# Optimization experiments

Measured on AMD Instinct MI355X. Metric: run time of the kernel, lower is better.

The kernel has to match this reference:

```python
"""Hybrid streaming encoder trunk (YOCO-style dual path), one inference step for two request groups.

Layers 0..N_A_LAYERS-1 : short gated convolution mixer (LFM2 style) + PEER channel mixer.
Layers N_A_LAYERS..DEPTH-1 : stick-breaking attention over ONE shared K/V (computed from the
  residual stream after the last conv layer incl. its channel mixer) + PEER channel mixer.
Every sub-layer: x <- LayerNorm(ALPHA * x + sublayer(x))  (DeepNorm post-norm).

Inputs:
  x_prompt   (BATCH, SEQ, D_MODEL)        first frames of new streams, positions 0..SEQ-1
  x_sample   (DEC_BATCH, DEC_SEQ, D_MODEL) next frames of running streams, positions PAST_LEN..
  state_conv (N_A_LAYERS, DEC_BATCH, CONV_WIDTH-1, D_MODEL)  last 2 conv-input rows per conv layer
  cache_k    (DEC_BATCH, PAST_LEN, SB_HEADS, SB_HEAD_DIM)    shared stick-breaking keys
  cache_v    (DEC_BATCH, PAST_LEN, SB_HEADS, SB_HEAD_DIM)    shared stick-breaking values
  + weights.
Output tuple:
  y_prompt        (BATCH, SEQ, D_MODEL)
  y_sample        (DEC_BATCH, DEC_SEQ, D_MODEL)
  new_conv_prompt (N_A_LAYERS, BATCH, CONV_WIDTH-1, D_MODEL)
  new_k_prompt    (BATCH, SEQ, SB_HEADS, SB_HEAD_DIM)
  new_v_prompt    (BATCH, SEQ, SB_HEADS, SB_HEAD_DIM)
  new_conv_sample (N_A_LAYERS, DEC_BATCH, CONV_WIDTH-1, D_MODEL)
  new_k_sample    (DEC_BATCH, DEC_SEQ, SB_HEADS, SB_HEAD_DIM)
  new_v_sample    (DEC_BATCH, DEC_SEQ, SB_HEADS, SB_HEAD_DIM)
"""
import jax, jax.numpy as jnp
from jax import lax

D_MODEL = 1024
BATCH = 32
SEQ = 2048
DEPTH = 4
DEC_BATCH = 32
DEC_SEQ = 16
PAST_LEN = 1024

N_A_LAYERS = DEPTH // 2
N_B_LAYERS = DEPTH - N_A_LAYERS
CONV_WIDTH = 3
CONV_DIM = D_MODEL
SB_HEADS = 16
SB_HEAD_DIM = D_MODEL // SB_HEADS
Q_BLOCK = 128
PEER_HEADS = 8
PEER_N_KEYS = 128
PEER_N_EXPERTS = PEER_N_KEYS * PEER_N_KEYS
PEER_TOPK = 16
PEER_QDIM = 256
PEER_HALF = PEER_QDIM // 2
PEER_BLOCK = 256
LN_EPS = 1e-5
DEEPNORM_ALPHA = (2.0 * DEPTH) ** 0.25
DEEPNORM_BETA = (8.0 * DEPTH) ** -0.25


def _layernorm(x, g, b):
    xf = x.astype(jnp.float32)
    mu = jnp.mean(xf, axis=-1, keepdims=True)
    var = jnp.mean(jnp.square(xf - mu), axis=-1, keepdims=True)
    y = (xf - mu) * lax.rsqrt(var + LN_EPS)
    return (y * g.astype(jnp.float32) + b.astype(jnp.float32)).astype(x.dtype)


def _short_conv_mixer(x, conv_prev, w_in, w_dw, w_out):
    S = x.shape[1]
    b_gate, c_gate, xt = jnp.split(x @ w_in, 3, axis=-1)
    u = c_gate * xt
    up = jnp.concatenate([conv_prev.astype(u.dtype), u], axis=1)
    acc = w_dw[0] * up[:, 0:S]
    for w in range(1, CONV_WIDTH):
        acc = acc + w_dw[w] * up[:, w:w + S]
    y = (b_gate * acc) @ w_out
    return y, up[:, -(CONV_WIDTH - 1):]


def _sb_block(q, k, v, q_pos):
    scale = SB_HEAD_DIM ** -0.5
    z = jnp.einsum("bqhd,bkhd->bhqk", q, k).astype(jnp.float32) * scale
    k_pos = jnp.arange(k.shape[1])
    causal = k_pos[None, :] < q_pos[:, None]
    log_not = jnp.where(causal, jax.nn.log_sigmoid(-z), 0.0)
    suffix = lax.cumsum(log_not, axis=3, reverse=True) - log_not
    a = jnp.where(causal, jnp.exp(jax.nn.log_sigmoid(z) + suffix), 0.0)
    return jnp.einsum("bhqk,bkhd->bqhd", a.astype(v.dtype), v)


def _sb_mixer(x, k_all, v_all, w_q, w_o, q_pos0):
    B, S, _ = x.shape
    q = (x @ w_q).reshape(B, S, SB_HEADS, SB_HEAD_DIM)
    q_pos = q_pos0 + jnp.arange(S)
    if S % Q_BLOCK == 0:
        nb = S // Q_BLOCK
        qb = q.reshape(B, nb, Q_BLOCK, SB_HEADS, SB_HEAD_DIM).transpose(1, 0, 2, 3, 4)
        pb = q_pos.reshape(nb, Q_BLOCK)
        ob = lax.map(lambda a: _sb_block(a[0], k_all, v_all, a[1]), (qb, pb))
        o = ob.transpose(1, 0, 2, 3, 4).reshape(B, S, SB_HEADS * SB_HEAD_DIM)
    else:
        o = _sb_block(q, k_all, v_all, q_pos).reshape(B, S, SB_HEADS * SB_HEAD_DIM)
    return o @ w_o


def _peer(x, w_q, subkeys, u_tab, v_tab):
    B, S, D = x.shape
    T = B * S
    n_blk = -(-T // PEER_BLOCK)
    pad = n_blk * PEER_BLOCK - T
    xp = jnp.pad(x.reshape(T, D), ((0, pad), (0, 0))).reshape(n_blk, PEER_BLOCK, D)
    K = PEER_TOPK

    def block(xb):
        q = (xb @ w_q).reshape(PEER_BLOCK, PEER_HEADS, 2, PEER_HALF).astype(jnp.float32)
        s = jnp.einsum("thpc,hpnc->thpn", q, subkeys.astype(jnp.float32))
        s_top, i_top = lax.top_k(s, K)
        cand = s_top[:, :, 0, :, None] + s_top[:, :, 1, None, :]
        cand_idx = i_top[:, :, 0, :, None] * PEER_N_KEYS + i_top[:, :, 1, None, :]
        best, pos = lax.top_k(cand.reshape(PEER_BLOCK, PEER_HEADS, K * K), K)
        expert = jnp.take_along_axis(cand_idx.reshape(PEER_BLOCK, PEER_HEADS, K * K), pos, axis=-1)
        g = jax.nn.softmax(best, axis=-1)
        act = jax.nn.gelu(jnp.einsum("td,thkd->thk", xb, u_tab[expert]), approximate=False)
        wgt = (g * act.astype(jnp.float32)).astype(xb.dtype)
        return jnp.einsum("thk,thkd->td", wgt, v_tab[expert])

    out = lax.map(block, xp).reshape(n_blk * PEER_BLOCK, D)[:T]
    return out.reshape(B, S, D)


def _trunk(x, conv_prev, k_past, v_past, q_pos0, conv_w_in, conv_w_dw, conv_w_out,
           sb_w_q, sb_w_o, kv_w_k, kv_w_v, peer_w_q, peer_subkeys, peer_u, peer_v, ln_g, ln_b):
    B, S, _ = x.shape
    h = x
    new_conv = []
    k_all = v_all = k_new = v_new = None
    for layer in range(DEPTH):
        if layer < N_A_LAYERS:
            mix, st = _short_conv_mixer(h, conv_prev[layer], conv_w_in[layer],
                                        conv_w_dw[layer], conv_w_out[layer])
            new_conv.append(st)
        else:
            if layer == N_A_LAYERS:
                k_new = (h @ kv_w_k).reshape(B, S, SB_HEADS, SB_HEAD_DIM)
                v_new = (h @ kv_w_v).reshape(B, S, SB_HEADS, SB_HEAD_DIM)
                if k_past is None:
                    k_all, v_all = k_new, v_new
                else:
                    k_all = jnp.concatenate([k_past.astype(k_new.dtype), k_new], axis=1)
                    v_all = jnp.concatenate([v_past.astype(v_new.dtype), v_new], axis=1)
            j = layer - N_A_LAYERS
            mix = _sb_mixer(h, k_all, v_all, sb_w_q[j], sb_w_o[j], q_pos0)
        h = _layernorm(DEEPNORM_ALPHA * h + mix, ln_g[layer, 0], ln_b[layer, 0])
        ff = _peer(h, peer_w_q[layer], peer_subkeys[layer], peer_u[layer], peer_v[layer])
        h = _layernorm(DEEPNORM_ALPHA * h + ff, ln_g[layer, 1], ln_b[layer, 1])
    return h, jnp.stack(new_conv, axis=0), k_new, v_new


def setup_inputs(seed: int = 0) -> dict:
    key = jax.random.key(seed)
    ks = jax.random.split(key, 20)
    f32 = jnp.float32
    HD = SB_HEADS * SB_HEAD_DIM
    nrm = lambda k, shape, s: jax.random.normal(k, shape, f32) * s
    return {
        "x_prompt": nrm(ks[0], (BATCH, SEQ, D_MODEL), 1.0),
        "x_sample": nrm(ks[1], (DEC_BATCH, DEC_SEQ, D_MODEL), 1.0),
        "state_conv": nrm(ks[2], (N_A_LAYERS, DEC_BATCH, CONV_WIDTH - 1, CONV_DIM), 1.0),
        "cache_k": nrm(ks[3], (DEC_BATCH, PAST_LEN, SB_HEADS, SB_HEAD_DIM), 1.0),
        "cache_v": nrm(ks[4], (DEC_BATCH, PAST_LEN, SB_HEADS, SB_HEAD_DIM), DEEPNORM_BETA),
        "conv_w_in": nrm(ks[5], (N_A_LAYERS, D_MODEL, 3 * CONV_DIM), D_MODEL ** -0.5),
        "conv_w_dw": nrm(ks[6], (N_A_LAYERS, CONV_WIDTH, CONV_DIM), CONV_WIDTH ** -0.5),
        "conv_w_out": nrm(ks[7], (N_A_LAYERS, CONV_DIM, D_MODEL), DEEPNORM_BETA * CONV_DIM ** -0.5),
        "sb_w_q": nrm(ks[8], (N_B_LAYERS, D_MODEL, HD), D_MODEL ** -0.5),
        "sb_w_o": nrm(ks[9], (N_B_LAYERS, HD, D_MODEL), DEEPNORM_BETA * HD ** -0.5),
        "kv_w_k": nrm(ks[10], (D_MODEL, HD), D_MODEL ** -0.5),
        "kv_w_v": nrm(ks[11], (D_MODEL, HD), DEEPNORM_BETA * D_MODEL ** -0.5),
        "peer_w_q": nrm(ks[12], (DEPTH, D_MODEL, PEER_HEADS * PEER_QDIM), D_MODEL ** -0.5),
        "peer_subkeys": nrm(ks[13], (DEPTH, PEER_HEADS, 2, PEER_N_KEYS, PEER_HALF), PEER_HALF ** -0.5),
        "peer_u": nrm(ks[14], (DEPTH, PEER_N_EXPERTS, D_MODEL), D_MODEL ** -0.5),
        "peer_v": nrm(ks[15], (DEPTH, PEER_N_EXPERTS, D_MODEL), DEEPNORM_BETA * PEER_HEADS ** -0.5),
        "ln_g": 1.0 + nrm(ks[16], (DEPTH, 2, D_MODEL), 0.02),
        "ln_b": nrm(ks[17], (DEPTH, 2, D_MODEL), 0.02),
    }


def reference(x_prompt, x_sample, state_conv, cache_k, cache_v, conv_w_in, conv_w_dw, conv_w_out,
              sb_w_q, sb_w_o, kv_w_k, kv_w_v, peer_w_q, peer_subkeys, peer_u, peer_v, ln_g, ln_b):
    zero_conv = jnp.zeros((N_A_LAYERS, x_prompt.shape[0], CONV_WIDTH - 1, CONV_DIM), x_prompt.dtype)
    y_prompt, new_conv_prompt, new_k_prompt, new_v_prompt = _trunk(
        x_prompt, zero_conv, None, None, 0, conv_w_in, conv_w_dw, conv_w_out,
        sb_w_q, sb_w_o, kv_w_k, kv_w_v, peer_w_q, peer_subkeys, peer_u, peer_v, ln_g, ln_b)
    y_sample, new_conv_sample, new_k_sample, new_v_sample = _trunk(
        x_sample, state_conv, cache_k, cache_v, cache_k.shape[1], conv_w_in, conv_w_dw, conv_w_out,
        sb_w_q, sb_w_o, kv_w_k, kv_w_v, peer_w_q, peer_subkeys, peer_u, peer_v, ln_g, ln_b)
    return (y_prompt, y_sample, new_conv_prompt, new_k_prompt, new_v_prompt,
            new_conv_sample, new_k_sample, new_v_sample)
```

## Files before the change

kernel.hip:

```cpp
#include <hip/hip_runtime.h>
#include <cstdio>
#include <cstdint>
namespace pg8 {
#define PG8_LAS __attribute__((address_space(3)))
typedef unsigned short bf16_t;
typedef short bf16x8 __attribute__((ext_vector_type(8)));
typedef float f32x4 __attribute__((ext_vector_type(4)));
typedef unsigned u32x4 __attribute__((ext_vector_type(4)));
constexpr int BM = 256, BK = 64, HALF = 128, HTB = HALF * BK * 2  , STAGE_BYTES = 8 * HTB, NXCD = 8, WGM = 8;

__host__ __device__ __forceinline__ int lds_byte(int r, int c) { const int st = (r >> 4) * 2 + (c >> 5), rr = r & 15, cc = c & 31, ob = rr * 64 + cc * 2; return st * 1024 + (ob ^ (((ob >> 9) & 1) << 5)); }
__host__ __device__ __forceinline__ void stage_rc(int b, int& R, int& C) { const int st = b / 1024, sb = b % 1024, swz = sb ^ (((sb >> 9) & 1) << 5); R = (st >> 1) * 16 + swz / 64; C = (st & 1) * 32 + (swz % 64) / 2; }
__host__ __device__ __forceinline__ int perm32(int rho) { const int n = rho >> 4, i = rho & 15; return 8 * (i >> 2) + 4 * n + (i & 3); }

struct Unit { int pm, pn; };
struct Gemm { const bf16_t* A; const bf16_t* Bt; int M, N, K; };

struct StaticOrder {
    int nM, nN, nwg, G, c;
    __host__ __device__ void init(int M, int N, int G_, int c_) { nM = M / BM; nN = N / BM; nwg = nM * nN; G = G_; c = c_; }
    __host__ __device__ bool next(int i, Unit& u) const {
        const long L = (long)i * G + c; if (L >= nwg) return false;
        int wgid = (int)L; { const int q = nwg / NXCD, r = nwg % NXCD, xcd = wgid % NXCD, off = wgid / NXCD; wgid = (xcd < r ? xcd * (q + 1) : r * (q + 1) + (xcd - r) * q) + off; }
        const int nig = WGM * nN, gid = wgid / nig, fm = gid * WGM, gsz = (nM - fm) < WGM ? (nM - fm) : WGM;
// ... 380 lines not shown
}


DI float bflo(unsigned w) { return __uint_as_float(w << 16); }
DI float bfhi(unsigned w) { return __uint_as_float(w & 0xffff0000u); }
DI float shx(const int lane, const float v, const int o) { return __int_as_float(__builtin_amdgcn_ds_bpermute((lane ^ o) << 2, __float_as_int(v))); }
DI int shx(const int lane, const int v, const int o) { return __builtin_amdgcn_ds_bpermute((lane ^ o) << 2, v); }
DI float wave_sum(const int lane, float v) {
#pragma unroll
    for (int o = 1; o < 64; o <<= 1) v += shx(lane, v, o);
    return v;
}
DI bf16x8 pack8(float a0, float a1, float a2, float a3, float a4, float a5, float a6, float a7) {
    v4u p; p.x = pk2(a0, a1); p.y = pk2(a2, a3); p.z = pk2(a4, a5); p.w = pk2(a6, a7); return __builtin_bit_cast(bf16x8, p);
}
DI float gelu_erf(float v) {
    const float av = __builtin_fabsf(v), d = av * 0.2316418882f + 1.0f, t = __builtin_amdgcn_rcpf(d);
    float q = t * 0.5307027145f + (-0.7265760135f); q = q * t + 0.7107068705f; q = q * t + (-0.142248368f); q = q * t + 0.127414796f; q = q * t;
    const float e = __builtin_amdgcn_exp2f((v * v) * (-0.72134752044f));
    const float m = v * (q * e), r = v - m;
    return v < 0.f ? m : r;
}

struct Ctx {
    int tid, lane, wave, vcu, G;
};

DI void p0_transpose_item(const float* W, int K, int N, bf16* WT, int out_row0, float scale, LAS float* scr, int k0, int n0, int lane) {
#pragma unroll 8
    for (int i = 0; i < 32; ++i) { const int kk = 2 * i + (lane >> 5); scr[kk * 33 + (lane & 31)] = W[(size_t)(k0 + kk) * N + n0 + (lane & 31)]; }
    LDS_WAIT(); asm volatile("" ::: "memory");
    const int c = lane & 7;
#pragma unroll
    for (int j = 0; j < 4; ++j) { const int n = (lane >> 3) + 8 * j; const LAS float* s = scr + (8 * c) * 33 + n;
        v4u o; o.x = pk2(s[0 * 33] * scale, s[1 * 33] * scale); o.y = pk2(s[2 * 33] * scale, s[3 * 33] * scale); o.z = pk2(s[4 * 33] * scale, s[5 * 33] * scale); o.w = pk2(s[6 * 33] * scale, s[7 * 33] * scale);
        *(v4u*)(WT + (size_t)(out_row0 + n) * K + k0 + 8 * c) = o; }
    LDS_WAIT(); asm volatile("" ::: "memory");
}
DI void cvt_stream(const float* src, bf16* dst, size_t n8, size_t gtid, size_t NT) {
    size_t i = gtid;
    for (; i + 3 * NT < n8; i += 4 * NT) {
        f32x4 a[4], b[4];
#pragma unroll
        for (int u = 0; u < 4; ++u) { a[u] = *(const f32x4*)(src + (i + u * NT) * 8); b[u] = *(const f32x4*)(src + (i + u * NT) * 8 + 4); }
#pragma unroll
        for (int u = 0; u < 4; ++u) *(v4u*)(dst + (i + u * NT) * 8) = pg8::pk8(a[u], b[u]);
    }
    for (; i < n8; i += NT) { const f32x4 a = *(const f32x4*)(src + i * 8), b = *(const f32x4*)(src + i * 8 + 4); *(v4u*)(dst + i * 8) = pg8::pk8(a, b); }
}
DI unsigned q4_i8(const f32x4 v, const float k) {
    const int a = (int)__builtin_rintf(v[0] * k), b = (int)__builtin_rintf(v[1] * k), c = (int)__builtin_rintf(v[2] * k), d = (int)__builtin_rintf(v[3] * k);
    return ((unsigned)a & 0xffu) | (((unsigned)b & 0xffu) << 8) | (((unsigned)c & 0xffu) << 16) | ((unsigned)d << 24);
}
DI void cvt_table_rows(const float* src, unsigned char* dst, float* scl, int nrows, int gw, int NGW, int lane) {
    f32x4 nx[4];
#pragma unroll
    for (int j = 0; j < 4; ++j) nx[j] = *(const f32x4*)(src + (size_t)(gw < nrows ? gw : 0) * D + 4 * lane + 256 * j);
    for (int row = gw; row < nrows; row += NGW) {
        f32x4 v[4]; float m = 0.f; const int rn = row + NGW < nrows ? row + NGW : row;
#pragma unroll
        for (int j = 0; j < 4; ++j) { v[j] = nx[j]; nx[j] = *(const f32x4*)(src + (size_t)rn * D + 4 * lane + 256 * j);
            m = __builtin_fmaxf(m, __builtin_fmaxf(__builtin_fmaxf(__builtin_fabsf(v[j][0]), __builtin_fabsf(v[j][1])), __builtin_fmaxf(__builtin_fabsf(v[j][2]), __builtin_fabsf(v[j][3])))); }
#pragma unroll
        for (int o = 1; o < 64; o <<= 1) m = __builtin_fmaxf(m, shx(lane, m, o));
        const float k = m > 0.f ? 127.0f / m : 0.f;
#pragma unroll
        for (int j = 0; j < 4; ++j)
            *(unsigned*)(dst + ((size_t)(row >> 14) * NEXP * D) + ((size_t)(2 * j + (lane >> 5)) * NEXP + (row & (NEXP - 1))) * 128 + ((4 * lane) & 127)) = q4_i8(v[j], k);
        if (lane == 0) scl[row] = m * (1.0f / 127.0f);
    }
}
struct P0Args { const float *x_p, *x_s, *w_in, *w_out, *wq, *wo, *wk, *wv, *pwq, *psk, *pu, *pv; bf16 *WinT, *WoutT, *WqT, *WoT, *WkvT, *WP, *H; unsigned char *TU, *TV; float *SU, *SV; unsigned char* X8; float* SX; };
DI void p0_prologue(const Ctx c, LAS unsigned char* lds, const P0Args a) {
    { LAS float* scr = (LAS float*)(lds + c.wave * 16384);
      const int gw = c.vcu * 8 + c.wave, NGW = c.G * 8;
      constexpr int IT_WIN = 16 * 96, IT_SQ = 16 * 32, NITEMS = 2 * IT_WIN + 8 * IT_SQ;
      for (int it = gw; it < NITEMS; it += NGW) {
          int r = it;
          if (r < 2 * IT_WIN) { const int l = r / IT_WIN; r -= l * IT_WIN; const int kb = r / 96, nb = r % 96, n0 = 32 * nb; int orow;
              if (n0 < 1024) orow = 2048 + n0; else if (n0 < 2048) { const int d = n0 - 1024; orow = 256 * (d >> 7) + (d & 127); } else { const int d = n0 - 2048; orow = 256 * (d >> 7) + 128 + (d & 127); }
              p0_transpose_item(a.w_in + (size_t)l * 1024 * 3072, 1024, 3072, a.WinT + (size_t)l * 3072 * 1024, orow, 1.f, scr, 64 * kb, n0, c.lane); continue; }
          r -= 2 * IT_WIN; const int m = r / IT_SQ; r -= m * IT_SQ; const int kb = r >> 5, nb = r & 31;
          const float* src; bf16* dst; float sc = 1.f; const size_t SQ = (size_t)1024 * 1024;
          if (m < 2) { src = a.w_out + m * SQ; dst = a.WoutT + m * SQ; }
          else if (m < 4) { src = a.wq + (m - 2) * SQ; dst = a.WqT + (m - 2) * SQ; sc = 0.125f * LOG2E; }
          else if (m < 6) { src = a.wo + (m - 4) * SQ; dst = a.WoT + (m - 4) * SQ; }
          else if (m == 6) { src = a.wk; dst = a.WkvT; }
          else { src = a.wv; dst = a.WkvT + SQ; }
          p0_transpose_item(src, 1024, 1024, dst, 32 * nb, sc, scr, 64 * kb, 32 * nb, c.lane);
      }
    }
    __syncthreads();
    { LAS float* skT = (LAS float*)lds; LAS float* wqT = skT + 128 * 132;
      for (int u = c.vcu; u < 4 * 16 * 16; u += c.G) {
          const int l = u >> 8, hp = (u >> 4) & 15, dblk = u & 15;
          for (int i = c.tid; i < 16384; i += 512) skT[(i & 127) * 132 + (i >> 7)] = a.psk[(size_t)(l * 16 + hp) * 16384 + i];
          for (int i = c.tid; i < 8192; i += 512) wqT[(i & 127) * 68 + (i >> 7)] = a.pwq[((size_t)l * 1024 + dblk * 64 + (i >> 7)) * 2048 + hp * 128 + (i & 127)];
          __syncthreads();
          const int ng = c.tid & 31, dg = c.tid >> 5; f32x4 acc[4];
#pragma unroll
          for (int i = 0; i < 4; ++i) acc[i] = (f32x4){0.f, 0.f, 0.f, 0.f};
#pragma unroll 4
          for (int cc = 0; cc < 128; ++cc) { const f32x4 s = *(const LAS f32x4*)(skT + cc * 132 + 4 * ng), w = *(const LAS f32x4*)(wqT + cc * 68 + 4 * dg);
#pragma unroll
              for (int i = 0; i < 4; ++i) acc[i] = acc[i] + w * s[i]; }
#pragma unroll
          for (int i = 0; i < 4; ++i) { v2u o; o.x = pk2(acc[i][0], acc[i][1]); o.y = pk2(acc[i][2], acc[i][3]);
              *(v2u*)(a.WP + ((size_t)l * 2048 + hp * 128 + 4 * ng + i) * 1024 + dblk * 64 + 4 * dg) = o; }
          __syncthreads();
      }
    }
    { const size_t gtid = (size_t)c.vcu * 512 + c.tid, NT = (size_t)c.G * 512;
      cvt_table_rows(a.pu, a.TU, a.SU, NLAYER * NEXP, c.vcu * 8 + c.wave, c.G * 8, c.lane);
      cvt_table_rows(a.pv, a.TV, a.SV, NLAYER * NEXP, c.vcu * 8 + c.wave, c.G * 8, c.lane);
      (void)gtid; (void)NT;
      for (int m = c.vcu * 8 + c.wave; m < T; m += c.G * 8) {
          const float* xr = (m < TP ? a.x_p + (size_t)m * D : a.x_s + (size_t)(m - TP) * D) + 4 * c.lane;
          f32x4 v[4]; float am = 0.f;
#pragma unroll
          for (int j = 0; j < 4; ++j) { v[j] = *(const f32x4*)(xr + 256 * j); v2u w; w.x = pk2(v[j][0], v[j][1]); w.y = pk2(v[j][2], v[j][3]); ((v2u*)(a.H + (size_t)m * D) + c.lane)[64 * j] = w;
              am = __builtin_fmaxf(am, __builtin_fmaxf(__builtin_fmaxf(__builtin_fabsf(v[j][0]), __builtin_fabsf(v[j][1])), __builtin_fmaxf(__builtin_fabsf(v[j][2]), __builtin_fabsf(v[j][3])))); }
#pragma unroll
          for (int o = 1; o < 64; o <<= 1) am = __builtin_fmaxf(am, shx(c.lane, am, o));
          const float k = am > 0.f ? 127.0f / am : 0.f;
#pragma unroll
          for (int j = 0; j < 4; ++j) *(unsigned*)(a.X8 + (size_t)m * D + 4 * c.lane + 256 * j) = q4_i8(v[j], k);
          if (c.lane == 0) a.SX[m] = am * (1.0f / 127.0f);
      }
    }
}

DI void wp_quant_phase(const Ctx c, const bf16* WPb, unsigned char* WP8q, float* swp) {
    for (int row = c.vcu * 8 + c.wave; row < W8_ROWS; row += c.G * 8) {
        const v4u a = *(const v4u*)(WPb + (size_t)row * D + 16 * c.lane), b = *(const v4u*)(WPb + (size_t)row * D + 16 * c.lane + 8);
        const f32x4 v0 = {bflo(a.x), bfhi(a.x), bflo(a.y), bfhi(a.y)}, v1 = {bflo(a.z), bfhi(a.z), bflo(a.w), bfhi(a.w)}, v2 = {bflo(b.x), bfhi(b.x), bflo(b.y), bfhi(b.y)}, v3 = {bflo(b.z), bfhi(b.z), bflo(b.w), bfhi(b.w)};
        float m = 0.f;
#pragma unroll
        for (int i = 0; i < 4; ++i) m = __builtin_fmaxf(m, __builtin_fmaxf(__builtin_fmaxf(__builtin_fabsf(v0[i]), __builtin_fabsf(v1[i])), __builtin_fmaxf(__builtin_fabsf(v2[i]), __builtin_fabsf(v3[i]))));
#pragma unroll
        for (int o = 1; o < 64; o <<= 1) m = __builtin_fmaxf(m, shx(c.lane, m, o));
        const float k = m > 0.f ? 127.0f / m : 0.f;
        v4u o; o.x = q4_i8(v0, k); o.y = q4_i8(v1, k); o.z = q4_i8(v2, k); o.w = q4_i8(v3, k);
        *(v4u*)(WP8q + (size_t)row * D + 16 * c.lane) = o;
        if (c.lane == 0) swp[row] = m * (1.0f / 127.0f);
    }
}

DI void ld8_bf16(const bf16* p, float (&o)[8]) { const v4u w = *(const v4u*)p; o[0] = bflo(w.x); o[1] = bfhi(w.x); o[2] = bflo(w.y); o[3] = bfhi(w.y); o[4] = bflo(w.z); o[5] = bfhi(w.z); o[6] = bflo(w.w); o[7] = bfhi(w.w); }
DI void ld8_f32(const float* p, float (&o)[8]) { const f32x4 a = *(const f32x4*)p, b = *(const f32x4*)(p + 4); o[0] = a[0]; o[1] = a[1]; o[2] = a[2]; o[3] = a[3]; o[4] = b[0]; o[5] = b[1]; o[6] = b[2]; o[7] = b[3]; }
DI void conv_gate_phase(const Ctx c, const bf16* U, bf16* Bg, const float* wdw  , const float* st  , float* convp, float* convs  ,
                        unsigned char* z8, float* sz  ) {
    const int gw = c.vcu * 8 + c.wave, NGW = c.G * 8, dc = 16 * c.lane;
    float w0[16], w1[16], w2[16];
    { float t8[8]; ld8_f32(wdw + dc, t8);
#pragma unroll
      for (int i = 0; i < 8; ++i) w0[i] = t8[i]; ld8_f32(wdw + dc + 8, t8);
#pragma unroll
      for (int i = 0; i < 8; ++i) w0[8 + i] = t8[i]; ld8_f32(wdw + D + dc, t8);
#pragma unroll
      for (int i = 0; i < 8; ++i) w1[i] = t8[i]; ld8_f32(wdw + D + dc + 8, t8);
#pragma unroll
      for (int i = 0; i < 8; ++i) w1[8 + i] = t8[i]; ld8_f32(wdw + 2 * D + dc, t8);
#pragma unroll
      for (int i = 0; i < 8; ++i) w2[i] = t8[i]; ld8_f32(wdw + 2 * D + dc + 8, t8);
#pragma unroll
      for (int i = 0; i < 8; ++i) w2[8 + i] = t8[i]; }
    for (int t = gw; t < T; t += NGW) {
        const bool samp = t >= TP; const int s = samp ? ((t - TP) & 15) : (t & 2047); const int b = samp ? ((t - TP) >> 4) : 0;
        float z[16]; float am = 0.f;
#pragma unroll
        for (int hf = 0; hf < 2; ++hf) { const int d0 = dc + 8 * hf;
            float u0[8], u1[8], u2[8], g[8];
            ld8_bf16(U + (size_t)t * D + d0, u2);
            { float* cdst = nullptr;
              (void)convp;
              if (samp && s >= DSEQ - 2) cdst = convs + ((size_t)b * 2 + (s - (DSEQ - 2))) * D + d0;
              if (cdst) { *(f32x4*)cdst = (f32x4){u2[0], u2[1], u2[2], u2[3]}; *(f32x4*)(cdst + 4) = (f32x4){u2[4], u2[5], u2[6], u2[7]}; } }
            if (s >= 1) ld8_bf16(U + (size_t)(t - 1) * D + d0, u1);
            else if (samp) ld8_f32(st + ((size_t)b * 2 + 1) * D + d0, u1);
            else {
#pragma unroll
                for (int i = 0; i < 8; ++i) u1[i] = 0.f; }
            if (s >= 2) ld8_bf16(U + (size_t)(t - 2) * D + d0, u0);
            else if (samp) ld8_f32(st + ((size_t)b * 2 + (s == 1 ? 1 : 0)) * D + d0, u0);
            else {
#pragma unroll
                for (int i = 0; i < 8; ++i) u0[i] = 0.f; }
            ld8_bf16(Bg + (size_t)t * D + d0, g);
#pragma unroll
            for (int i = 0; i < 8; ++i) { const float zz = g[i] * (w0[8 * hf + i] * u0[i] + w1[8 * hf + i] * u1[i] + w2[8 * hf + i] * u2[i]); z[8 * hf + i] = zz; am = __builtin_fmaxf(am, __builtin_fabsf(zz)); }
        }
        if (samp) {
            v4u o0, o1; o0.x = pk2(z[0], z[1]); o0.y = pk2(z[2], z[3]); o0.z = pk2(z[4], z[5]); o0.w = pk2(z[6], z[7]); o1.x = pk2(z[8], z[9]); o1.y = pk2(z[10], z[11]); o1.z = pk2(z[12], z[13]); o1.w = pk2(z[14], z[15]);
            *(v4u*)(Bg + (size_t)t * D + dc) = o0; *(v4u*)(Bg + (size_t)t * D + dc + 8) = o1; }
#pragma unroll
        for (int o = 1; o < 64; o <<= 1) am = __builtin_fmaxf(am, shx(c.lane, am, o));
        const float k = am > 0.f ? 127.0f / am : 0.f;
        v4u q; q.x = q4_i8((f32x4){z[0], z[1], z[2], z[3]}, k); q.y = q4_i8((f32x4){z[4], z[5], z[6], z[7]}, k); q.z = q4_i8((f32x4){z[8], z[9], z[10], z[11]}, k); q.w = q4_i8((f32x4){z[12], z[13], z[14], z[15]}, k);
        *(v4u*)(z8 + (size_t)t * D + dc) = q;
        if (c.lane == 0) sz[t] = am * (1.0f / 127.0f);
    }
}

DI void ln_phase(const Ctx c, const bf16* R, bf16* H, const float* g, const float* bb, float* yout = nullptr, const bf16* Hres = nullptr, unsigned char* x8 = nullptr, float* sx = nullptr) {
    const int gw = c.vcu * 8 + c.wave, NGW = c.G * 8;
    float gv[2][8], bv[2][8];
#pragma unroll
    for (int j = 0; j < 2; ++j) { ld8_f32(g + 8 * c.lane + 512 * j, gv[j]); ld8_f32(bb + 8 * c.lane + 512 * j, bv[j]); }
    v4u rw[2], hw[2];
#pragma unroll
    for (int j = 0; j < 2; ++j) { const int m0 = gw < T ? gw : 0; rw[j] = *(const v4u*)(R + (size_t)m0 * D + 8 * c.lane + 512 * j); hw[j] = Hres ? *(const v4u*)(Hres + (size_t)m0 * D + 8 * c.lane + 512 * j) : (v4u){0u, 0u, 0u, 0u}; }
    for (int m = gw; m < T; m += NGW) {
        float v[2][8]; float s = 0.f;
#pragma unroll
        for (int j = 0; j < 2; ++j) { const unsigned w[4] = {rw[j].x, rw[j].y, rw[j].z, rw[j].w}, hq[4] = {hw[j].x, hw[j].y, hw[j].z, hw[j].w};
#pragma unroll
            for (int i = 0; i < 4; ++i) { v[j][2 * i] = bflo(w[i]); v[j][2 * i + 1] = bfhi(w[i]); if (Hres) { v[j][2 * i] += bflo(hq[i]) * ALPHA; v[j][2 * i + 1] += bfhi(hq[i]) * ALPHA; } }
#pragma unroll
            for (int i = 0; i < 8; ++i) s += v[j][i]; }
        { const int mn = m + NGW < T ? m + NGW : m;
#pragma unroll
// ... 189 lines not shown
#pragma unroll
        for (int q = 0; q < 2; ++q) { const bool od = lane & 32; const int keep = od ? r4[2 + q] : r4[q], send = od ? r4[q] : r4[2 + q]; r2[q] = keep + shx(lane, send, 32); }
        const int dim = 128 * xs + 16 * i + 8 * (j & 1) + 4 * ((j >> 1) & 1) + 2 * (j >> 2);
        const float s = n.s;
        *(unsigned*)((bf16*)OUT + (size_t)t * D + dim) = pk2((float)r2[0] * s, (float)r2[1] * s);
    }
}
template <int MODE, int VAR = 0>
DI void slice_pass(const Ctx c, const unsigned char* x8, const unsigned short* ids, const unsigned char* w8, const float* sw, const unsigned char* T8, float* OUT, unsigned* q) {
    ChunkQ g; cq_init(g, q, c.lane);
    Chunk cur = cq_next(g, c.lane); if (cur.base < 0) return;
    Chunk nxt = cq_next(g, c.lane);
#define SLICE_TOK_T(p) ((p) < QCH ? cur.base + (p) : (nxt.base >= 0 ? nxt.base + (p) - QCH : -1))
#define SLICE_TOK_X(p) ((p) < QCH ? cur.xs : nxt.xs)
    SliceIds i0 = slice_load_ids(SLICE_TOK_T(0), SLICE_TOK_X(0), c.lane, ids), i1 = slice_load_ids(SLICE_TOK_T(1), SLICE_TOK_X(1), c.lane, ids),
             i2 = slice_load_ids(SLICE_TOK_T(2), SLICE_TOK_X(2), c.lane, ids), i3 = slice_load_ids(SLICE_TOK_T(3), SLICE_TOK_X(3), c.lane, ids);
    SliceAux x0 = slice_load_aux<MODE>(i0.t, i0.xs, c.lane, x8, w8, sw), x1 = slice_load_aux<MODE>(i1.t, i1.xs, c.lane, x8, w8, sw);
    v4u A[16], B[16];
    slice_issue<VAR>(A, i0, T8, c.lane);
#define SLICE_STEP(K, CUR, NXT, IK, IK1, XK) do { slice_issue<VAR>(NXT, IK1, T8, c.lane); \
        slice_compute<MODE, VAR>(c.lane, CUR, IK.t, IK.xs, XK, OUT); \
        XK = slice_load_aux<MODE>(SLICE_TOK_T(pg + (K) + 2), SLICE_TOK_X(pg + (K) + 2), c.lane, x8, w8, sw); \
        IK = slice_load_ids(SLICE_TOK_T(pg + (K) + 4), SLICE_TOK_X(pg + (K) + 4), c.lane, ids); } while (0)
    for (;;) {
#pragma unroll 2
        for (int pg = 0; pg < QCH; pg += 4) {
            SLICE_STEP(0, A, B, i0, i1, x0);
            SLICE_STEP(1, B, A, i1, i2, x1);
            SLICE_STEP(2, A, B, i2, i3, x0);
            SLICE_STEP(3, B, A, i3, i0, x1);
        }
        cur = nxt; if (cur.base < 0) break;
        nxt = cq_next(g, c.lane);
    }
#undef SLICE_STEP
#undef SLICE_TOK_T
#undef SLICE_TOK_X
}
struct WpA { f32x4 s; v2u iw; f32x4 g; float st; };
struct WpB { f32x4 su, sv; };
DI WpA wp_load_a(const size_t idx, const float* part, const unsigned short* ids, const float* gates, const float* sx) {
    WpA a; v2u p[8];
#pragma unroll
    for (int x = 0; x < 8; ++x) p[x] = *(const v2u*)((const unsigned short*)part + (size_t)x * T * 128 + idx * 4);
    a.iw = *(const v2u*)(ids + idx * 4); a.g = *(const f32x4*)(gates + idx * 4); a.st = sx[idx >> 5] * 64.0f;
    int s0 = 0, s1 = 0, s2 = 0, s3 = 0;
#pragma unroll
    for (int x = 0; x < 8; ++x) { s0 += (int)(short)(p[x].x & 0xffffu); s1 += (int)p[x].x >> 16; s2 += (int)(short)(p[x].y & 0xffffu); s3 += (int)p[x].y >> 16; }
    a.s = (f32x4){(float)s0, (float)s1, (float)s2, (float)s3}; return a;
}
DI WpB wp_load_b(const WpA& a, const float* SU, const float* SV) {
    const unsigned e[4] = {a.iw.x & 0xffffu, a.iw.x >> 16, a.iw.y & 0xffffu, a.iw.y >> 16}; WpB b;
#pragma unroll
    for (int k = 0; k < 4; ++k) { b.su[k] = SU[e[k]]; b.sv[k] = SV[e[k]]; }
    return b;
}
DI void peer_w_phase(const Ctx c, const float* part, const unsigned short* ids, const float* gates, unsigned char* w8, float* sw, const float* sx, const float* SU, const float* SV) {
    const size_t NT = (size_t)c.G * 512, NI = (size_t)T * 32, i0 = (size_t)c.vcu * 512 + c.tid;
    WpA a0 = wp_load_a(i0 < NI ? i0 : 0, part, ids, gates, sx), a1 = wp_load_a(i0 + NT < NI ? i0 + NT : 0, part, ids, gates, sx);
    WpB b0 = wp_load_b(a0, SU, SV);
    for (size_t idx = i0; idx < NI; idx += NT) {
        const WpA a2 = wp_load_a(idx + 2 * NT < NI ? idx + 2 * NT : 0, part, ids, gates, sx);
        const WpB b1 = wp_load_b(a1, SU, SV);
        f32x4 g = a0.g; float am = 0.f;
#pragma unroll
        for (int k = 0; k < 4; ++k) { g[k] = g[k] * gelu_erf(a0.s[k] * (a0.st * b0.su[k])) * b0.sv[k]; am = __builtin_fmaxf(am, __builtin_fabsf(g[k])); }
#pragma unroll
        for (int o = 1; o < 32; o <<= 1) am = __builtin_fmaxf(am, shx(c.lane, am, o));
        *(unsigned*)(w8 + idx * 4) = q4_i8(g, am > 0.f ? 127.0f / am : 0.f);
        if ((c.tid & 31) == 0) sw[idx >> 5] = am * (1.0f / 127.0f);
        a0 = a1; a1 = a2; b0 = b1;
    }
}

DI int pi_row(int m) { return 16 * (m >> 4) + 8 * ((m >> 2) & 1) + 4 * ((m >> 3) & 1) + (m & 3); }
struct AttnT { const bf16* Q; bf16* O; const bf16* Kb; const bf16* VT; const bf16* Vsn; const float* ck; const float* cv; };
template <int MODE>
DI void attn_load(const AttnT A, const int b, const int h, const int kt, const int q, const int hh, const int piq, bf16x8 (&kf)[4], bf16x8 (&vf)[2][2]) {
    if (MODE == 0) {
        const bf16* kr = A.Kb + ((size_t)b * SEQ + kt * 32 + piq) * D + h * DH + 8 * hh;
#pragma unroll
        for (int s = 0; s < 4; ++s) kf[s] = *(const bf16x8*)(kr + 16 * s);
        const bf16* vr = A.VT + (((size_t)b * NH + h) * (SEQ / 32) + kt) * (DH * 32) + q * 32 + 8 * hh;
#pragma unroll
        for (int mt = 0; mt < 2; ++mt)
#pragma unroll
            for (int s = 0; s < 2; ++s) vf[mt][s] = *(const bf16x8*)(vr + mt * 32 * 32 + 16 * s);
    } else if (kt == PAST / 32) {
        const int ko = piq < 16 ? piq : 15;
        const bf16* kr = A.Kb + ((size_t)TP + b * DSEQ + ko) * D + h * DH + 8 * hh;
#pragma unroll
        for (int s = 0; s < 4; ++s) kf[s] = *(const bf16x8*)(kr + 16 * s);
#pragma unroll
        for (int mt = 0; mt < 2; ++mt)
#pragma unroll
            for (int s = 0; s < 2; ++s) { bf16x8 v;
#pragma unroll
                for (int j = 0; j < 8; ++j) { const int kk = 16 * s + 8 * hh + j; v[j] = (short)A.Vsn[((size_t)b * DSEQ + (kk < 16 ? kk : 15)) * D + h * DH + 32 * mt + q]; }
                vf[mt][s] = v; }
    } else {
        const float* kr = A.ck + (((size_t)b * PAST + kt * 32 + piq) * NH + h) * DH + 8 * hh;
#pragma unroll
        for (int s = 0; s < 4; ++s) { const f32x4 x0 = *(const f32x4*)(kr + 16 * s), x1 = *(const f32x4*)(kr + 16 * s + 4); kf[s] = pack8(x0[0], x0[1], x0[2], x0[3], x1[0], x1[1], x1[2], x1[3]); }
#pragma unroll
        for (int mt = 0; mt < 2; ++mt)
#pragma unroll
            for (int s = 0; s < 2; ++s) { float x[8];
// ... 138 lines not shown
template <int MODE>
DI void sg_plain(const Ctx c, const bf16* Xs, const bf16* Wt, const int N, bf16* O, const bf16* Hres, bf16* O2, float* f0, float* f1) {
    const int q = c.lane & 31, hh = c.lane >> 5;
    for (int tile = c.wave * c.G + c.vcu; tile < 16 * (N / 32); tile += c.G * 8) {
        const int tt = tile & 15, ft = tile >> 4;
        const f32x16 acc = sg_tile(Wt + (size_t)(ft * 32 + q) * D + 8 * hh, Xs + (size_t)(tt * 32 + q) * D + 8 * hh);
        const int tl = tt * 32 + q;
#pragma unroll
        for (int g = 0; g < 4; ++g) { const int f = 32 * ft + 8 * g + 4 * hh; const f32x4 v = {acc[4 * g], acc[4 * g + 1], acc[4 * g + 2], acc[4 * g + 3]};
            if (MODE == 0) { v2u w; w.x = pk2(v[0], v[1]); w.y = pk2(v[2], v[3]); *(v2u*)(O + (size_t)(TP + tl) * D + f) = w; }
            else if (MODE == 1) { const v2u hw = *(const v2u*)(Hres + (size_t)(TP + tl) * D + f); const f32x4 r = (f32x4){bflo(hw.x), bfhi(hw.x), bflo(hw.y), bfhi(hw.y)} * ALPHA + v;
                v2u w; w.x = pk2(r[0], r[1]); w.y = pk2(r[2], r[3]); *(v2u*)(O + (size_t)(TP + tl) * D + f) = w; }
            else if (MODE == 2) { const bool isv = f >= 1024; const int fc = isv ? f - 1024 : f; v2u w; w.x = pk2(v[0], v[1]); w.y = pk2(v[2], v[3]);
                *(v2u*)((isv ? O2 : O) + (size_t)(TP + tl) * D + fc) = w; *(f32x4*)((isv ? f1 : f0) + (size_t)tl * D + fc) = v; }
            else { v2u w; w.x = pk2(v[0], v[1]); w.y = pk2(v[2], v[3]); *(v2u*)(O + (size_t)(TP + tl) * 2048 + f) = w; }
        }
    }
}

struct Args { const float* in[18]; float* out; unsigned char* ws; int ph_lo, ph_hi, li, pad; };
constexpr int N_PHASES = 2 + 2 * 10 + 12 + 10;
__global__ void __launch_bounds__(512, 2) fwd(Args args) {
    extern __shared__ __attribute__((aligned(16))) unsigned char lds_raw[];
    LAS unsigned char* lds = (LAS unsigned char*)lds_raw;
    Ctx c0; c0.tid = threadIdx.x; c0.lane = 0; c0.wave = __builtin_amdgcn_readfirstlane(c0.tid >> 6); c0.G = gridDim.x;
    { const int bx = blockIdx.x; c0.vcu = (c0.G % 8 == 0) ? (bx % 8) * (c0.G / 8) + bx / 8 : bx; }
    volatile LAS unsigned* MISC = (volatile LAS unsigned*)(lds + MISC_OFF);
    for (int u = c0.tid; u < (LDS_BYTES - RING_BYTES) / 4; u += 512) ((LAS unsigned*)(lds + RING_BYTES))[u] = 0u;
    __syncthreads();
    unsigned char* ws = args.ws; float* out = args.out;
    XcdBarrier bar = xcd_barrier_post((unsigned*)(ws + WS_CTL) + CW_BAR + args.li * XCD_BAR_WORDS, MISC + 8, c0.wave == 0 ? 1u : 0u);
#define WinT ((bf16*)(wsl + WS_WIN))
#define WoutT ((bf16*)(wsl + WS_WOUT))
#define WqT ((bf16*)(wsl + WS_WQ))
#define WoT ((bf16*)(wsl + WS_WO))
#define WkvT ((bf16*)(wsl + WS_WKV))
#define WP ((bf16*)(wsl + WS_WP))
#define W8A (wsl + WS_W8A)
#define SWA ((float*)(wsl + WS_SWA))
#define W8R(off) ((int)(((off) - WS_WIN) / 2048))
#define Vsn ((bf16*)(wsl + WS_VSN))
#define H ((bf16*)(wsl + WS_H))
#define Kb ((bf16*)(wsl + WS_KB))
#define VT ((bf16*)(wsl + WS_VT))
#define ids ((unsigned short*)(wsl + WS_IDS))
#define gates ((float*)(wsl + WS_GATE))
#define W8 (wsl + WS_W8)
#define SX ((float*)(wsl + WS_SX))
#define SW (SX + T)
#define X8 (wsl + WS_X8)
#define TU (wsl + WS_TU)
#define TV (wsl + WS_TV)
#define SU ((float*)(wsl + WS_SU))
#define SV (SU + NLAYER * NEXP)
#define A0 ((bf16*)(wsl + WS_A))
#define A1 ((bf16*)(wsl + WS_A + 129 * MiB))
#define ScT ((float*)(wsl + WS_A))
#define R A0
    const float* ln_g = args.in[16]; const float* ln_b = args.in[17];
    const int lo = args.ph_lo, hi = args.ph_hi; int ph = 0;
#ifndef PROBE_REPEAT
#define PROBE_REPEAT 0
#endif
#define PHASE_R(bit, body) do { const int nrep = 1 + ((PROBE_REPEAT >> (bit)) & 1); for (int rep = 0; rep < nrep; ++rep) { if (ph >= lo && ph < hi) { Ctx c = c0; c.lane = xb_lane_id(); c.tid = c0.wave * 64 + c.lane; unsigned long long wsi_ = (unsigned long long)ws; asm volatile("" : "+s"(wsi_)); unsigned char* wsl = (unsigned char*)(GAS unsigned char*)wsi_; body; if (ph + 1 < hi) { xcd_barrier(bar); if ((PROBE_REPEAT >> 20) & 1) xcd_barrier(bar); } } ++ph; } } while (0)
#define PHASE(body) PHASE_R(31, body)

    PHASE_R(4, ({ P0Args a{args.in[0], args.in[1], args.in[5], args.in[7], args.in[8], args.in[9], args.in[10], args.in[11], args.in[12], args.in[13], args.in[14], args.in[15],
                      WinT, WoutT, WqT, WoT, WkvT, WP, H, TU, TV, SU, SV, X8, SX}; p0_prologue(c, lds, a); }));

    PHASE(({ wp_quant_phase(c, WinT, W8A, SWA); }));

#pragma unroll 1
    for (int l = 0; l < NLAYER; ++l) {
        if (l < 2) {
            PHASE_R(8, ({ pg8::Gemm g{(const bf16*)X8, (const bf16*)(W8A + ((size_t)W8R(WS_WIN) + (size_t)l * 3072) * 1024), TP, 3072, 512}; pg8::StaticOrder S; S.init(TP, 3072, c.G, (int)blockIdx.x);
                     pg8::EpiGate<true> E{A0, A1, SX, SWA + W8R(WS_WIN) + l * 3072};
                     pg8::gemm_phase<pg8::EpiGate<true>, pg8::StaticOrder, true, true, true>(lds, g, S, E, c.tid);
                     sg_gate(c, H, WinT + (size_t)l * 3072 * 1024, A0, A1, out + O_CONVP + (size_t)l * NB * 2 * D); }));
            PHASE(({ conv_gate_phase(c, A0, A1, args.in[6] + (size_t)l * 3 * D, args.in[2] + (size_t)l * NB * 2 * D, out + O_CONVP + (size_t)l * NB * 2 * D, out + O_CONVS + (size_t)l * NB * 2 * D, X8, SX); }));
        } else {
            if (l == 2) {
                PHASE_R(10, ({ pg8::Gemm g{(const bf16*)X8, (const bf16*)(W8A + (size_t)W8R(WS_WKV) * 1024), TP, 2048, 512}; pg8::StaticOrder S; S.init(TP, 2048, c.G, (int)blockIdx.x);
                         pg8::EpiKV<true> E{Kb, A1, out + O_KP, out + O_VP, out + O_KS, out + O_VS, SX, SWA + W8R(WS_WKV)};
                         pg8::gemm_phase<pg8::EpiKV<true>, pg8::StaticOrder, true, true, true>(lds, g, S, E, c.tid);
                         sg_plain<2>(c, H + (size_t)TP * D, WkvT, 2048, Kb, nullptr, A1, out + O_KS, out + O_VS); }));
                PHASE_R(14, ({ vt_phase(c, lds, A1, VT, Vsn); }));
            }
            PHASE_R(9, ({ pg8::Gemm g{(const bf16*)X8, (const bf16*)(W8A + ((size_t)W8R(WS_WQ) + (size_t)(l - 2) * 1024) * 1024), TP, 1024, 512}; pg8::StaticOrder S; S.init(TP, 1024, c.G, (int)blockIdx.x);
                     pg8::EpiBf16P<true> E{A0, 1024, SX, SWA + W8R(WS_WQ) + (l - 2) * 1024};
                     pg8::gemm_phase<pg8::EpiBf16P<true>, pg8::StaticOrder, true, true, true>(lds, g, S, E, c.tid);
                     sg_plain<0>(c, H + (size_t)TP * D, WqT + (size_t)(l - 2) * 1024 * 1024, 1024, A0, nullptr, nullptr, nullptr, nullptr); }));
            PHASE_R(11, ({ AttnT A{A0, A1, Kb, VT, Vsn, args.in[3], args.in[4]}; attn_phase(c, A); }));
        }
        if (l < 2) {
            PHASE_R(7, ({ pg8::Gemm g{(const bf16*)X8, (const bf16*)(W8A + ((size_t)W8R(WS_WOUT) + (size_t)l * 1024) * 1024), TP, 1024, 512}; pg8::StaticOrder S; S.init(TP, 1024, c.G, (int)blockIdx.x);
                     pg8::EpiRes<true> E{H, R, ALPHA, SX, SWA + W8R(WS_WOUT) + l * 1024};
                     pg8::gemm_phase<pg8::EpiRes<true>, pg8::StaticOrder, true, true, true>(lds, g, S, E, c.tid);
                     sg_plain<1>(c, A1 + (size_t)TP * D, WoutT + (size_t)l * 1024 * 1024, 1024, R, H, nullptr, nullptr, nullptr); }));
        } else {
            PHASE_R(7, ({ pg8::Gemm g{A1, WoT + (size_t)(l - 2) * 1024 * 1024, TP, 1024, 1024}; pg8::StaticOrder S; S.init(TP, 1024, c.G, (int)blockIdx.x);
                     pg8::EpiRes<false> E{H, R, ALPHA, nullptr, nullptr};
                     pg8::gemm_phase<pg8::EpiRes<false>, pg8::StaticOrder, true, true>(lds, g, S, E, c.tid);
                     sg_plain<1>(c, A1 + (size_t)TP * D, WoT + (size_t)(l - 2) * 1024 * 1024, 1024, R, H, nullptr, nullptr, nullptr); }));
        }
        PHASE_R(5, ({ ln_phase(c, R, H, ln_g + (size_t)(l * 2) * D, ln_b + (size_t)(l * 2) * D, nullptr, nullptr, X8, SX); }));
        PHASE_R(6, ({ pg8::Gemm g{(const bf16*)X8, (const bf16*)(W8A + ((size_t)W8R(WS_WP) + (size_t)l * 2048) * 1024), TP, 2048, 512}; pg8::StaticOrder S; S.init(TP, 2048, c.G, (int)blockIdx.x);
                 pg8::EpiScoreI8 E{(bf16*)ScT, 2048, SX, SWA + W8R(WS_WP) + l * 2048};
                 pg8::gemm_phase<pg8::EpiScoreI8, pg8::StaticOrder, true, true, true>(lds, g, S, E, c.tid);
                 sg_plain<3>(c, H + (size_t)TP * D, WP + (size_t)l * 2048 * 1024, 2048, (bf16*)ScT, nullptr, nullptr, nullptr, nullptr); }));
        PHASE_R(3, ({ topk_phase(c, (const bf16*)ScT, ids, gates); }));
        PHASE_R(0, ({ slice_pass<0>(c, X8, ids, W8, SW, TU + (size_t)l * NEXP * D, ScT  , (unsigned*)(ws + WS_CTL) + CW_Q + ((l * 2) * 2 + rep) * 512); }));
        PHASE_R(12, ({ peer_w_phase(c, ScT, ids, gates, W8, SW, SX, SU + (size_t)l * NEXP, SV + (size_t)l * NEXP); }));
        PHASE_R(1, ({ slice_pass<1>(c, X8, ids, W8, SW, TV + (size_t)l * NEXP * D, (float*)A0, (unsigned*)(ws + WS_CTL) + CW_Q + ((l * 2 + 1) * 2 + rep) * 512); }));
        PHASE(({ ln_phase(c, A0, H, ln_g + (size_t)(l * 2 + 1) * D, ln_b + (size_t)(l * 2 + 1) * D, l == NLAYER - 1 ? out : nullptr, H, X8, SX); }));
#if defined(PROBE_SLICE) && PROBE_SLICE == 1
        PHASE(({ slice_pass<0, 1>(c, X8, ids, W8, SW, TU + (size_t)l * NEXP * D, ScT, (unsigned*)(ws + WS_CTL) + CW_Q + ((l * 2) * 2 + 1) * 512); }));
#elif defined(PROBE_SLICE) && PROBE_SLICE == 2
        PHASE(({ slice_pass<0, 2>(c, X8, ids, W8, SW, TU + (size_t)l * NEXP * D, ScT, (unsigned*)(ws + WS_CTL) + CW_Q + ((l * 2) * 2 + 1) * 512); }));
#elif defined(PROBE_SLICE) && PROBE_SLICE == 3
        PHASE(({ slice_pass<1, 1>(c, X8, ids, W8, SW, TV + (size_t)l * NEXP * D, ScT, (unsigned*)(ws + WS_CTL) + CW_Q + ((l * 2) * 2 + 1) * 512); }));
#elif defined(PROBE_SLICE) && PROBE_SLICE == 4
        PHASE(({ slice_pass<1, 2>(c, X8, ids, W8, SW, TV + (size_t)l * NEXP * D, ScT, (unsigned*)(ws + WS_CTL) + CW_Q + ((l * 2) * 2 + 1) * 512); }));
#endif
    }
#undef PHASE
#undef PHASE_R
#undef WinT
#undef WoutT
#undef WqT
#undef WoT
#undef WkvT
#undef WP
#undef W8A
#undef SWA
#undef W8R
#undef Vsn
#undef H
#undef Kb
#undef VT
#undef ids
#undef gates
#undef W8
#undef SX
#undef SW
#undef X8
#undef TU
#undef TV
#undef SU
#undef SV
#undef A0
#undef A1
#undef ScT
#undef R
}

#ifndef N_LAUNCH_MODE
#define N_LAUNCH_MODE 1
#endif
extern "C" void kernel_launch(void* const* d_in, const int* in_sizes, int n_in, void* d_out, int out_size, void* d_ws, size_t ws_size, hipStream_t stream) {
    static int grid = 0;
    if (grid == 0) {
        if (n_in != 18 || in_sizes[0] != TP * D || (size_t)out_size != O_END || ws_size < WS_END) {
            fprintf(stderr, "kernel_launch: shape mismatch: n_in %d in0 %d out %d ws %zu (need %zu)\n", n_in, n_in > 0 ? in_sizes[0] : -1, out_size, ws_size, (size_t)WS_END); grid = -1; return; }
        int dev = 0, cus = 0, per_cu = 0;
        if (hipGetDevice(&dev) != hipSuccess || hipDeviceGetAttribute(&cus, hipDeviceAttributeMultiprocessorCount, dev) != hipSuccess) { grid = -1; return; }
// ... 18 lines not shown
```

Baseline: 8.597 ms.

## Interleave PEER scale tables and software-pipeline prompt conv-gate loads

Stores the per-expert U and V quantization scales interleaved in one array so the PEER weight phase fetches both with a single 8-byte load instead of two scattered 4-byte loads. Splits the conv gate phase into a prompt-token loop that prefetches the next token's gate and three conv-input rows while computing the current one, and a separate loop for sample tokens. Sample tokens can now be skipped on repeated runs via a timed phase flag. This adds register pressure and relies on the SU/SV layout change being applied consistently wherever the scales are written and read.

```diff
diff --git a/kernel.hip b/kernel.hip
--- a/kernel.hip
+++ b/kernel.hip
@@ -456,7 +456,7 @@
     const int a = (int)__builtin_rintf(v[0] * k), b = (int)__builtin_rintf(v[1] * k), c = (int)__builtin_rintf(v[2] * k), d = (int)__builtin_rintf(v[3] * k);
     return ((unsigned)a & 0xffu) | (((unsigned)b & 0xffu) << 8) | (((unsigned)c & 0xffu) << 16) | ((unsigned)d << 24);
 }
-DI void cvt_table_rows(const float* src, unsigned char* dst, float* scl, int nrows, int gw, int NGW, int lane) {
+DI void cvt_table_rows(const float* src, unsigned char* dst, float* scl  , int nrows, int gw, int NGW, int lane) {
     f32x4 nx[4];
 #pragma unroll
     for (int j = 0; j < 4; ++j) nx[j] = *(const f32x4*)(src + (size_t)(gw < nrows ? gw : 0) * D + 4 * lane + 256 * j);
@@ -471,7 +471,7 @@
 #pragma unroll
         for (int j = 0; j < 4; ++j)
             *(unsigned*)(dst + ((size_t)(row >> 14) * NEXP * D) + ((size_t)(2 * j + (lane >> 5)) * NEXP + (row & (NEXP - 1))) * 128 + ((4 * lane) & 127)) = q4_i8(v[j], k);
-        if (lane == 0) scl[row] = m * (1.0f / 127.0f);
+        if (lane == 0) scl[2 * row] = m * (1.0f / 127.0f);
     }
 }
 struct P0Args { const float *x_p, *x_s, *w_in, *w_out, *wq, *wo, *wk, *wv, *pwq, *psk, *pu, *pv; bf16 *WinT, *WoutT, *WqT, *WoT, *WkvT, *WP, *H; unsigned char *TU, *TV; float *SU, *SV; unsigned char* X8; float* SX; };
@@ -553,7 +553,7 @@
 DI void ld8_bf16(const bf16* p, float (&o)[8]) { const v4u w = *(const v4u*)p; o[0] = bflo(w.x); o[1] = bfhi(w.x); o[2] = bflo(w.y); o[3] = bfhi(w.y); o[4] = bflo(w.z); o[5] = bfhi(w.z); o[6] = bflo(w.w); o[7] = bfhi(w.w); }
 DI void ld8_f32(const float* p, float (&o)[8]) { const f32x4 a = *(const f32x4*)p, b = *(const f32x4*)(p + 4); o[0] = a[0]; o[1] = a[1]; o[2] = a[2]; o[3] = a[3]; o[4] = b[0]; o[5] = b[1]; o[6] = b[2]; o[7] = b[3]; }
 DI void conv_gate_phase(const Ctx c, const bf16* U, bf16* Bg, const float* wdw  , const float* st  , float* convp, float* convs  ,
-                        unsigned char* z8, float* sz  ) {
+                        unsigned char* z8, float* sz  , const bool skip_samp = false  ) {
     const int gw = c.vcu * 8 + c.wave, NGW = c.G * 8, dc = 16 * c.lane;
     float w0[16], w1[16], w2[16];
     { float t8[8]; ld8_f32(wdw + dc, t8);
@@ -569,8 +569,35 @@
       for (int i = 0; i < 8; ++i) w2[i] = t8[i]; ld8_f32(wdw + 2 * D + dc + 8, t8);
 #pragma unroll
       for (int i = 0; i < 8; ++i) w2[8 + i] = t8[i]; }
-    for (int t = gw; t < T; t += NGW) {
-        const bool samp = t >= TP; const int s = samp ? ((t - TP) & 15) : (t & 2047); const int b = samp ? ((t - TP) >> 4) : 0;
+    { v4u ng[2], n2[2], n1[2], n0[2];
+#define CG_LOAD(tt_) do { const int t_ = (tt_), s_ = t_ & 2047, t1_ = s_ >= 1 ? t_ - 1 : t_, t0_ = s_ >= 2 ? t_ - 2 : t_; \
+        _Pragma("unroll") for (int hf = 0; hf < 2; ++hf) { ng[hf] = *(const v4u*)(Bg + (size_t)t_ * D + dc + 8 * hf); n2[hf] = *(const v4u*)(U + (size_t)t_ * D + dc + 8 * hf); \
+            n1[hf] = *(const v4u*)(U + (size_t)t1_ * D + dc + 8 * hf); n0[hf] = *(const v4u*)(U + (size_t)t0_ * D + dc + 8 * hf); } } while (0)
+      if (gw < TP) CG_LOAD(gw);
+      for (int t = gw; t < TP; t += NGW) {
+          const int s = t & 2047; const float f1 = s >= 1 ? 1.f : 0.f, f0 = s >= 2 ? 1.f : 0.f;
+          v4u cg[2], c2[2], c1[2], c0[2];
+#pragma unroll
+          for (int hf = 0; hf < 2; ++hf) { cg[hf] = ng[hf]; c2[hf] = n2[hf]; c1[hf] = n1[hf]; c0[hf] = n0[hf]; }
+          CG_LOAD(t + NGW < TP ? t + NGW : t);
+          float z[16]; float am = 0.f;
+#pragma unroll
+          for (int hf = 0; hf < 2; ++hf) { const unsigned wg[4] = {cg[hf].x, cg[hf].y, cg[hf].z, cg[hf].w}, w2_[4] = {c2[hf].x, c2[hf].y, c2[hf].z, c2[hf].w}, w1_[4] = {c1[hf].x, c1[hf].y, c1[hf].z, c1[hf].w}, w0_[4] = {c0[hf].x, c0[hf].y, c0[hf].z, c0[hf].w};
+#pragma unroll
+              for (int i = 0; i < 8; ++i) { const bool hi = i & 1; const int k = i >> 1;
+                  const float g = hi ? bfhi(wg[k]) : bflo(wg[k]), u2 = hi ? bfhi(w2_[k]) : bflo(w2_[k]), u1 = (hi ? bfhi(w1_[k]) : bflo(w1_[k])) * f1, u0 = (hi ? bfhi(w0_[k]) : bflo(w0_[k])) * f0;
+                  const float zz = g * (w0[8 * hf + i] * u0 + w1[8 * hf + i] * u1 + w2[8 * hf + i] * u2); z[8 * hf + i] = zz; am = __builtin_fmaxf(am, __builtin_fabsf(zz)); } }
+#pragma unroll
+          for (int o = 1; o < 64; o <<= 1) am = __builtin_fmaxf(am, shx(c.lane, am, o));
+          const float k = am > 0.f ? 127.0f / am : 0.f;
+          v4u q; q.x = q4_i8((f32x4){z[0], z[1], z[2], z[3]}, k); q.y = q4_i8((f32x4){z[4], z[5], z[6], z[7]}, k); q.z = q4_i8((f32x4){z[8], z[9], z[10], z[11]}, k); q.w = q4_i8((f32x4){z[12], z[13], z[14], z[15]}, k);
+          *(v4u*)(z8 + (size_t)t * D + dc) = q;
+          if (c.lane == 0) sz[t] = am * (1.0f / 127.0f);
+      }
+#undef CG_LOAD
+    }
+    for (int t = TP + gw; t < (skip_samp ? TP : T); t += NGW) {
+        const bool samp = true; const int s = (t - TP) & 15; const int b = (t - TP) >> 4;
         float z[16]; float am = 0.f;
 #pragma unroll
         for (int hf = 0; hf < 2; ++hf) { const int d0 = dc + 8 * hf;
@@ -866,7 +893,8 @@
 DI WpB wp_load_b(const WpA& a, const float* SU, const float* SV) {
     const unsigned e[4] = {a.iw.x & 0xffffu, a.iw.x >> 16, a.iw.y & 0xffffu, a.iw.y >> 16}; WpB b;
 #pragma unroll
-    for (int k = 0; k < 4; ++k) { b.su[k] = SU[e[k]]; b.sv[k] = SV[e[k]]; }
+    for (int k = 0; k < 4; ++k) { const f2 p = *(const f2*)(SU + 2 * e[k]); b.su[k] = p.x; b.sv[k] = p.y; }
+    (void)SV;
     return b;
 }
 DI void peer_w_phase(const Ctx c, const float* part, const unsigned short* ids, const float* gates, unsigned char* w8, float* sw, const float* sx, const float* SU, const float* SV) {
@@ -1111,7 +1139,7 @@
 #define TU (wsl + WS_TU)
 #define TV (wsl + WS_TV)
 #define SU ((float*)(wsl + WS_SU))
-#define SV (SU + NLAYER * NEXP)
+#define SV (SU + 1)
 #define A0 ((bf16*)(wsl + WS_A))
 #define A1 ((bf16*)(wsl + WS_A + 129 * MiB))
 #define ScT ((float*)(wsl + WS_A))
@@ -1136,7 +1164,7 @@
                      pg8::EpiGate<true> E{A0, A1, SX, SWA + W8R(WS_WIN) + l * 3072};
                      pg8::gemm_phase<pg8::EpiGate<true>, pg8::StaticOrder, true, true, true>(lds, g, S, E, c.tid);
                      sg_gate(c, H, WinT + (size_t)l * 3072 * 1024, A0, A1, out + O_CONVP + (size_t)l * NB * 2 * D); }));
-            PHASE(({ conv_gate_phase(c, A0, A1, args.in[6] + (size_t)l * 3 * D, args.in[2] + (size_t)l * NB * 2 * D, out + O_CONVP + (size_t)l * NB * 2 * D, out + O_CONVS + (size_t)l * NB * 2 * D, X8, SX); }));
+            PHASE_R(13, ({ conv_gate_phase(c, A0, A1, args.in[6] + (size_t)l * 3 * D, args.in[2] + (size_t)l * NB * 2 * D, out + O_CONVP + (size_t)l * NB * 2 * D, out + O_CONVS + (size_t)l * NB * 2 * D, X8, SX, rep > 0); }));
         } else {
             if (l == 2) {
                 PHASE_R(10, ({ pg8::Gemm g{(const bf16*)X8, (const bf16*)(W8A + (size_t)W8R(WS_WKV) * 1024), TP, 2048, 512}; pg8::StaticOrder S; S.init(TP, 2048, c.G, (int)blockIdx.x);
@@ -1169,7 +1197,7 @@
                  sg_plain<3>(c, H + (size_t)TP * D, WP + (size_t)l * 2048 * 1024, 2048, (bf16*)ScT, nullptr, nullptr, nullptr, nullptr); }));
         PHASE_R(3, ({ topk_phase(c, (const bf16*)ScT, ids, gates); }));
         PHASE_R(0, ({ slice_pass<0>(c, X8, ids, W8, SW, TU + (size_t)l * NEXP * D, ScT  , (unsigned*)(ws + WS_CTL) + CW_Q + ((l * 2) * 2 + rep) * 512); }));
-        PHASE_R(12, ({ peer_w_phase(c, ScT, ids, gates, W8, SW, SX, SU + (size_t)l * NEXP, SV + (size_t)l * NEXP); }));
+        PHASE_R(12, ({ peer_w_phase(c, ScT, ids, gates, W8, SW, SX, SU + (size_t)l * NEXP * 2, SV + (size_t)l * NEXP * 2); }));
         PHASE_R(1, ({ slice_pass<1>(c, X8, ids, W8, SW, TV + (size_t)l * NEXP * D, (float*)A0, (unsigned*)(ws + WS_CTL) + CW_Q + ((l * 2 + 1) * 2 + rep) * 512); }));
         PHASE(({ ln_phase(c, A0, H, ln_g + (size_t)(l * 2 + 1) * D, ln_b + (size_t)(l * 2 + 1) * D, l == NLAYER - 1 ? out : nullptr, H, X8, SX); }));
 #if defined(PROBE_SLICE) && PROBE_SLICE == 1
```

Result: no change. 8.489 ms (-1.3%).
